# Kernel tuning notes

Measured on AMD Instinct MI355X. Metric: run time of the kernel, lower is better.

Reference implementation:

```python
"""Hybrid chunk-causal streaming-encoder trunk (interleaved token mixers).

Layer i uses token mixer (i mod 3): 0 = differential attention (NoPE, block-causal
chunk mask), 1 = S5 grouped complex-diagonal state space (ZOH, associative scan, GLU),
2 = multi-scale retention (chunkwise recurrent, rotary, per-head decay).
Every layer: x += mixer(rmsnorm(x)); x += sqrelu_mlp(rmsnorm(x)). Final rmsnorm.

Input  x: (BATCH, SEQ, D_MODEL) float32
Output  : (BATCH, SEQ, D_MODEL)
"""
import math
import jax, jax.numpy as jnp
from jax import lax

D_MODEL = 2048
BATCH = 4
SEQ = 4096
DEPTH = 4

CHUNK = 64
N_MIXERS = 3
EPS = 1e-6
DA_HEAD_DIM = 128
DA_HEADS = D_MODEL // (2 * DA_HEAD_DIM)
DA_VALUE_DIM = 2 * DA_HEAD_DIM
Q_BLOCK = 128
S5_GROUP = 16
S5_GROUPS = D_MODEL // S5_GROUP
S5_STATE = 64
S5_DT_MIN = 0.001
S5_DT_MAX = 0.1
RET_QK_DIM = 256
RET_HEADS = D_MODEL // RET_QK_DIM
RET_V_DIM = 2 * RET_QK_DIM
ROPE_BASE = 10000.0
D_FF = 4 * D_MODEL
N_A = (DEPTH + N_MIXERS - 1) // N_MIXERS
N_B = (DEPTH + N_MIXERS - 2) // N_MIXERS
N_C = DEPTH // N_MIXERS


F32 = jnp.float32


def rmsnorm(x, g):
    xf = x.astype(F32)
    y = xf * lax.rsqrt(jnp.mean(xf * xf, axis=-1, keepdims=True) + EPS)
    return (y * g.astype(F32)).astype(x.dtype)


def rotary(t, pos):
    half = t.shape[-1] // 2
    inv = 1.0 / (ROPE_BASE ** jnp.linspace(0.0, 1.0, half, dtype=F32))
    ang = pos[:, None] * inv[None, :]
    cos = jnp.cos(ang)[None, :, None, :]
    sin = jnp.sin(ang)[None, :, None, :]
    t1, t2 = t[..., :half], t[..., half:]
    return jnp.concatenate([t1 * cos - t2 * sin, t1 * sin + t2 * cos], axis=-1)


def diff_attention(h, w_in, lam_p, subln_g, w_out, lambda_init):
    B, S, D = h.shape
    q, k, v = jnp.split(h @ w_in, 3, axis=-1)
    q = q.reshape(B, S, DA_HEADS, 2, DA_HEAD_DIM).astype(F32) * DA_HEAD_DIM ** -0.5
    k = k.reshape(B, S, DA_HEADS, 2, DA_HEAD_DIM).astype(F32)
    v = v.reshape(B, S, DA_HEADS, DA_VALUE_DIM).astype(F32)
    lp = lam_p.astype(F32)
    lam = jnp.exp(jnp.sum(lp[0] * lp[1])) - jnp.exp(jnp.sum(lp[2] * lp[3])) + lambda_init
    n_blk = S // Q_BLOCK
    k_chunk = jnp.arange(S) // CHUNK
    q_blocks = q.reshape(B, n_blk, Q_BLOCK, DA_HEADS, 2, DA_HEAD_DIM).swapaxes(0, 1)

    def block(args):
        qb, bi = args
        q_chunk = (bi * Q_BLOCK + jnp.arange(Q_BLOCK)) // CHUNK
        mask = k_chunk[None, :] <= q_chunk[:, None]
        s = jnp.einsum('bqhtd,bkhtd->bhtqk', qb, k)
        p = jax.nn.softmax(jnp.where(mask, s, -jnp.inf), axis=-1)
        pd = p[:, :, 0] - lam * p[:, :, 1]
        return jnp.einsum('bhqk,bkhe->bqhe', pd, v)

    o = lax.map(block, (q_blocks, jnp.arange(n_blk)))
    o = o.swapaxes(0, 1).reshape(B, S, DA_HEADS, DA_VALUE_DIM)
    o = o * lax.rsqrt(jnp.mean(o * o, axis=-1, keepdims=True) + EPS)
    o = o * subln_g.astype(F32) * (1.0 - lambda_init)
    return o.reshape(B, S, D).astype(h.dtype) @ w_out


def _scan_combine(first, second):
    a1r, a1i, b1r, b1i = first
    a2r, a2i, b2r, b2i = second
    ar = a2r * a1r - a2i * a1i
    ai = a2r * a1i + a2i * a1r
    br = a2r * b1r - a2i * b1i + b2r
    bi = a2r * b1i + a2i * b1r + b2i
    return (ar, ai, br, bi)


def s5_mixer(h, a_re, a_im, log_dt, b_re, b_im, c_re, c_im, d_skip, w_glu):
    B, S, D = h.shape
    lam_re = a_re.astype(F32)
    lam_im = a_im.astype(F32)
    dt = jnp.exp(log_dt.astype(F32))[:, None]
    mag = jnp.exp(lam_re * dt)
    ab_re = mag * jnp.cos(lam_im * dt)
    ab_im = mag * jnp.sin(lam_im * dt)
    den = lam_re * lam_re + lam_im * lam_im
    nr, ni = ab_re - 1.0, ab_im
    coef_re = (nr * lam_re + ni * lam_im) / den
    coef_im = (ni * lam_re - nr * lam_im) / den
    br, bim = b_re.astype(F32), b_im.astype(F32)
    bb_re = coef_re[..., None] * br - coef_im[..., None] * bim
    bb_im = coef_re[..., None] * bim + coef_im[..., None] * br
    cr, ci = c_re.astype(F32), c_im.astype(F32)
    a_seq_re = jnp.broadcast_to(ab_re, (S, S5_GROUPS, S5_STATE))
    a_seq_im = jnp.broadcast_to(ab_im, (S, S5_GROUPS, S5_STATE))
    u = h.astype(F32).reshape(B, S, S5_GROUPS, S5_GROUP)

    def per_sequence(u_s):
        bu_re = jnp.einsum('sgc,gpc->sgp', u_s, bb_re)
        bu_im = jnp.einsum('sgc,gpc->sgp', u_s, bb_im)
        _, _, x_re, x_im = lax.associative_scan(
            _scan_combine, (a_seq_re, a_seq_im, bu_re, bu_im), axis=0)
        return jnp.einsum('sgp,gcp->sgc', x_re, cr) - jnp.einsum('sgp,gcp->sgc', x_im, ci)

    y = lax.map(per_sequence, u).reshape(B, S, D)
    y = y + d_skip.astype(F32) * h.astype(F32)
    g = jax.nn.gelu(y).astype(h.dtype)
    val, gate = jnp.split(g @ w_glu, 2, axis=-1)
    return val * jax.nn.sigmoid(gate)


def retention_mixer(h, w_in, w_out):
    B, S, D = h.shape
    proj = h @ w_in
    q, k, v, g = jnp.split(proj, [D, 2 * D, 4 * D], axis=-1)
    pos = jnp.arange(S, dtype=F32)
    q = rotary(q.reshape(B, S, RET_HEADS, RET_QK_DIM).astype(F32), pos)
    k = rotary(k.reshape(B, S, RET_HEADS, RET_QK_DIM).astype(F32), pos) * RET_QK_DIM ** -0.5
    v = v.reshape(B, S, RET_HEADS, RET_V_DIM).astype(F32)
    log_gamma = jnp.log(1.0 - jnp.exp2(-5.0 - jnp.arange(RET_HEADS, dtype=F32)))
    idx = jnp.arange(CHUNK, dtype=F32)
    intra_decay = jnp.exp(log_gamma[:, None, None] * jnp.abs(idx[:, None] - idx[None, :]))
    q_decay = jnp.exp(log_gamma[None, :] * (idx[:, None] + 1.0))
    k_decay = jnp.exp(log_gamma[None, :] * (CHUNK - 1.0 - idx[:, None]))
    chunk_decay = jnp.exp(log_gamma * CHUNK)
    n_ch = S // CHUNK

    def to_chunks(t):
        return t.reshape(B, n_ch, CHUNK, *t.shape[2:]).swapaxes(0, 1)

    def step(R, inp):
        qc, kc, vc = inp
        s = jnp.einsum('bnhd,bmhd->bhnm', qc, kc) * intra_decay
        o = jnp.einsum('bhnm,bmhe->bnhe', s, vc)
        o = o + jnp.einsum('bnhd,bhde->bnhe', qc * q_decay[..., None], R)
        R = R * chunk_decay[None, :, None, None] + jnp.einsum(
            'bmhd,bmhe->bhde', kc * k_decay[..., None], vc)
        return R, o

    R0 = jnp.zeros((B, RET_HEADS, RET_QK_DIM, RET_V_DIM), F32)
    _, o = lax.scan(step, R0, (to_chunks(q), to_chunks(k), to_chunks(v)))
    o = o.swapaxes(0, 1).reshape(B, S, RET_HEADS, RET_V_DIM)
    o = o * lax.rsqrt(jnp.mean(o * o, axis=-1, keepdims=True) + EPS)
    o = (jax.nn.silu(g.astype(F32)) * o.reshape(B, S, RET_HEADS * RET_V_DIM)).astype(h.dtype)
    return o @ w_out


def sqrelu_mlp(h, w1, w2):
    a = jax.nn.relu(h @ w1)
    return (a * a) @ w2


def setup_inputs(seed: int = 0) -> dict:
    key = jax.random.key(seed)
    ks = jax.random.split(key, 24)
    D = D_MODEL

    def w(k, shape, fan_in):
        return jax.random.normal(k, shape, F32) * fan_in ** -0.5

    def gain(k, shape):
        return 1.0 + 0.02 * jax.random.normal(k, shape, F32)

    G, P, C = S5_GROUPS, S5_STATE, S5_GROUP
    return {
        "x": jax.random.normal(ks[0], (BATCH, SEQ, D), F32),
        "norm_mix": gain(ks[1], (DEPTH, D)),
        "norm_mlp": gain(ks[2], (DEPTH, D)),
        "norm_final": gain(ks[3], (D,)),
        "a_w_in": w(ks[4], (N_A, D, 3 * D), D),
        "a_lambda": 0.1 * jax.random.normal(ks[5], (N_A, 4, DA_HEAD_DIM), F32),
        "a_subln": gain(ks[6], (N_A, DA_VALUE_DIM)),
        "a_w_out": w(ks[7], (N_A, D, D), D),
        "b_a_re": -0.5 + 0.01 * jax.random.normal(ks[8], (N_B, G, P), F32),
        "b_a_im": jnp.pi * jnp.arange(P, dtype=F32)[None, None, :]
                  + 0.01 * jax.random.normal(ks[9], (N_B, G, P), F32),
        "b_log_dt": jax.random.uniform(ks[10], (N_B, G), F32,
                                       math.log(S5_DT_MIN), math.log(S5_DT_MAX)),
        "b_b_re": w(ks[11], (N_B, G, P, C), 2 * C),
        "b_b_im": w(ks[12], (N_B, G, P, C), 2 * C),
        "b_c_re": w(ks[13], (N_B, G, C, P), 2 * P),
        "b_c_im": w(ks[14], (N_B, G, C, P), 2 * P),
        "b_d": jax.random.normal(ks[15], (N_B, D), F32),
        "b_w_glu": w(ks[16], (N_B, D, 2 * D), D),
        "c_w_in": w(ks[17], (N_C, D, 6 * D), D),
        "c_w_out": w(ks[18], (N_C, 2 * D, D), 2 * D),
        "mlp_w1": w(ks[19], (DEPTH, D, D_FF), D),
        "mlp_w2": w(ks[20], (DEPTH, D_FF, D), D_FF),
    }


def reference(x, norm_mix, norm_mlp, norm_final, a_w_in, a_lambda, a_subln, a_w_out,
              b_a_re, b_a_im, b_log_dt, b_b_re, b_b_im, b_c_re, b_c_im, b_d, b_w_glu,
              c_w_in, c_w_out, mlp_w1, mlp_w2):
    for i in range(DEPTH):
        kind = i % N_MIXERS
        j = i // N_MIXERS
        h = rmsnorm(x, norm_mix[i])
        if kind == 0:
            lambda_init = 0.8 - 0.6 * math.exp(-0.3 * i)
            mix = diff_attention(h, a_w_in[j], a_lambda[j], a_subln[j], a_w_out[j], lambda_init)
        elif kind == 1:
            mix = s5_mixer(h, b_a_re[j], b_a_im[j], b_log_dt[j], b_b_re[j], b_b_im[j],
                           b_c_re[j], b_c_im[j], b_d[j], b_w_glu[j])
        else:
            mix = retention_mixer(h, c_w_in[j], c_w_out[j])
        x = x + mix
        x = x + sqrelu_mlp(rmsnorm(x, norm_mlp[i]), mlp_w1[i], mlp_w2[i])
    return rmsnorm(x, norm_final)
```

## Files before the change

### kernel.hip

```cpp
#include <hip/hip_runtime.h>
#include <hip/hip_cooperative_groups.h>
#include <cstdio>
#include <cstdint>
namespace cg = cooperative_groups;

#define LAS __attribute__((address_space(3)))
typedef unsigned short bf16_t;
typedef short bf16x8 __attribute__((ext_vector_type(8)));
typedef short s16x4 __attribute__((ext_vector_type(4)));
typedef float f32x4 __attribute__((ext_vector_type(4)));
typedef float f32x2 __attribute__((ext_vector_type(2)));
typedef float f32x16 __attribute__((ext_vector_type(16)));
typedef unsigned u32x4 __attribute__((ext_vector_type(4)));
typedef unsigned u32x2 __attribute__((ext_vector_type(2)));

constexpr int T_ = 16384, D_ = 2048, S_ = 4096;
constexpr float EPS_ = 1e-6f;
constexpr int LDS_BYTES = 156672;

constexpr size_t SZ_A_IN = 6144ull * 2048 * 2, SZ_A_OUT = 2048ull * 2048 * 2, SZ_W1 = 8192ull * 2048 * 2;
constexpr size_t OFF_WT_A_IN = 0;
constexpr size_t OFF_WT_A_OUT = OFF_WT_A_IN + 2 * SZ_A_IN;
constexpr size_t OFF_WT_GLU = OFF_WT_A_OUT + 2 * SZ_A_OUT;
constexpr size_t OFF_WT_C_IN = OFF_WT_GLU + 4096ull * 2048 * 2;
constexpr size_t OFF_WT_C_OUT = OFF_WT_C_IN + 12288ull * 2048 * 2;
constexpr size_t OFF_WT_W1 = OFF_WT_C_OUT + 2048ull * 4096 * 2;
constexpr size_t OFF_WT_W2 = OFF_WT_W1 + 4 * SZ_W1;
constexpr size_t OFF_XB = OFF_WT_W2 + 4 * SZ_W1;
constexpr size_t OFF_BIG = OFF_XB + (size_t)T_ * D_ * 2;
constexpr size_t OFF_OA = OFF_BIG + (size_t)T_ * 12288 * 2;
constexpr size_t OFF_SS = OFF_OA + (size_t)T_ * 4096 * 2;
constexpr size_t OFF_RSSQ = OFF_SS + 9ull * T_ * 4;
constexpr size_t OFF_ROT = OFF_RSSQ + (size_t)T_ * 8 * 4;
constexpr size_t OFF_S5B = OFF_ROT + 4096ull * 128 * 8;
constexpr size_t OFF_S5C = OFF_S5B + 128ull * 128 * 16 * 2;
constexpr size_t OFF_S5AB = OFF_S5C + 128ull * 16 * 128 * 2;
constexpr size_t WS_END = OFF_S5AB + 128ull * 64 * 8;
constexpr size_t OFF_SSP = WS_END;
constexpr size_t OFF_RSQP = OFF_SSP + 9ull * 32 * T_ * 4;
constexpr size_t OFF_RSFIN = OFF_RSQP + 8ull * T_ * 8 * 4;
constexpr size_t OFF_BAR = OFF_RSFIN + (size_t)T_ * 4;
constexpr size_t WS_NEED = OFF_BAR + 256;
constexpr size_t OFF_ATT_SCR = OFF_BIG + (size_t)T_ * 6144 * 2;

struct Params {
    const float* x; const float* norm_mix; const float* norm_mlp; const float* norm_final;
    const float* a_w_in; const float* a_lambda; const float* a_subln; const float* a_w_out;
    const float* b_a_re; const float* b_a_im; const float* b_log_dt; const float* b_b_re; const float* b_b_im;
    const float* b_c_re; const float* b_c_im; const float* b_d; const float* b_w_glu;
    const float* c_w_in; const float* c_w_out; const float* mlp_w1; const float* mlp_w2;
    float* out; unsigned char* ws;
};

__device__ __forceinline__ unsigned cvt_pk_bf16(float lo, float hi) { unsigned r; asm volatile("v_cvt_pk_bf16_f32 %0, %1, %2" : "=v"(r) : "v"(lo), "v"(hi)); return r; }
__device__ __forceinline__ float bf2f(unsigned short b) { return __uint_as_float(((unsigned)b) << 16); }
__device__ __forceinline__ float bflo(unsigned w) { return __uint_as_float(w << 16); }
__device__ __forceinline__ float bfhi(unsigned w) { return __uint_as_float(w & 0xffff0000u); }
__device__ __forceinline__ unsigned short f2bf(float f) { return (unsigned short)(cvt_pk_bf16(f, 0.f) & 0xffffu); }

__device__ __forceinline__ int otid() { int t = threadIdx.x; asm volatile("" : "+v"(t)); return t; }
__device__ __forceinline__ int obid() { int t = blockIdx.x; asm volatile("" : "+s"(t)); return t; }

namespace pg8 {
constexpr int BM = 256, BK = 64, HALF = 128, HTB = HALF * BK * 2, STAGE_BYTES = 8 * HTB, NXCD = 8, WGM = 8;
__device__ __forceinline__ int lds_byte(int r, int c) { const int st = (r >> 4) * 2 + (c >> 5), rr = r & 15, cc = c & 31, ob = rr * 64 + cc * 2; return st * 1024 + (ob ^ (((ob >> 9) & 1) << 5)); }
__device__ __forceinline__ void stage_rc(int b, int& R, int& C) { const int st = b / 1024, sb = b % 1024, swz = sb ^ (((sb >> 9) & 1) << 5); R = (st >> 1) * 16 + swz / 64; C = (st & 1) * 32 + (swz % 64) / 2; }
struct Unit { int pm, pn; };
struct Gemm { const bf16_t* A; const bf16_t* Bt; int M, N, K; };
struct StaticOrder {
    int nM, nN, nwg, G, c;
    __device__ void init(int M, int N, int G_, int c_) { nM = M / BM; nN = N / BM; nwg = nM * nN; G = G_; c = c_; }
    __device__ bool next(int i, Unit& u) const {
        const long L = (long)i * G + c; if (L >= nwg) return false;
        int wgid = (int)L; { const int q = nwg / NXCD, r = nwg % NXCD, xcd = wgid % NXCD, off = wgid / NXCD; wgid = (xcd < r ? xcd * (q + 1) : r * (q + 1) + (xcd - r) * q) + off; }
        const int nig = WGM * nN, gid = wgid / nig, fm = gid * WGM, gsz = (nM - fm) < WGM ? (nM - fm) : WGM;
// ... 2 lines not shown
};

#define GAS __attribute__((address_space(1)))
struct EpiBf {
    bf16_t* O; int ldc; const float* ss; int mode; const f32x2* rot;
    __device__ __forceinline__ void operator()(const f32x4 (&acc)[2][2][4][2], const Unit& u, int wr, int wc, int fr, int fq) const {
        const int row0 = u.pm * BM + wr * 64 + fr, colt = u.pn * BM + wc * 32 + 8 * fq;
        int sub = 0;
        if (mode == 1) sub = 1;
        else if (mode == 2) { sub = u.pn < 8 ? 2 : (u.pn < 16 ? 3 : (u.pn < 32 ? 0 : 4)); }
        const GAS float* ssg = (const GAS float*)ss + (size_t)(fq * 8) * T_ + row0;
        float rs8[8];
#pragma unroll
        for (int r = 0; r < 8; ++r) { float a = 0.f;
#pragma unroll
            for (int sl = 0; sl < 8; ++sl) a += ssg[(size_t)sl * T_ + (r >> 2) * HALF + (r & 3) * 16];
            rs8[r] = a; }
#pragma unroll
        for (int r = 0; r < 8; ++r) { float a = rs8[r]; a += __shfl_xor(a, 16); a += __shfl_xor(a, 32); rs8[r] = rsqrtf(a * (1.0f / D_) + EPS_); }
        GAS bf16_t* Og = (GAS bf16_t*)O;
        if (sub == 2 || sub == 3) {
            const GAS f32x2* rotg = (const GAS f32x2*)rot + wc * 32 + 8 * fq;
#pragma unroll
            for (int ai = 0; ai < 2; ++ai) {
                f32x2 cs[4][2][4];
#pragma unroll
                for (int m = 0; m < 4; ++m) { const int row = row0 + ai * HALF + m * 16; const GAS f32x2* rp = rotg + (size_t)(row & (S_ - 1)) * 128;
#pragma unroll
                    for (int n = 0; n < 2; ++n)
#pragma unroll
                        for (int j = 0; j < 4; ++j) cs[m][n][j] = rp[n * 4 + j]; }
#pragma unroll
                for (int m = 0; m < 4; ++m) { const int row = row0 + ai * HALF + m * 16;
                    const float ksc = (sub == 3) ? 0.0625f * rs8[ai * 4 + m] : rs8[ai * 4 + m];
                    GAS bf16_t* rowp = Og + (size_t)row * ldc + colt;
                    u32x4 w1, w2;
#pragma unroll
                    for (int n = 0; n < 2; ++n) {
                        const f32x4 t1 = acc[ai][0][m][n] * ksc, t2 = acc[ai][1][m][n] * ksc;
                        f32x4 o1, o2;
#pragma unroll
                        for (int j = 0; j < 4; ++j) { const f32x2 c2 = cs[m][n][j]; o1[j] = t1[j] * c2.x - t2[j] * c2.y; o2[j] = t1[j] * c2.y + t2[j] * c2.x; }
                        w1[2 * n] = cvt_pk_bf16(o1[0], o1[1]); w1[2 * n + 1] = cvt_pk_bf16(o1[2], o1[3]); w2[2 * n] = cvt_pk_bf16(o2[0], o2[1]); w2[2 * n + 1] = cvt_pk_bf16(o2[2], o2[3]);
                    }
                    *(GAS u32x4*)(rowp) = w1; *(GAS u32x4*)(rowp + HALF) = w2;
                }
            }
        } else {
#pragma unroll
            for (int ai = 0; ai < 2; ++ai)
#pragma unroll
                for (int m = 0; m < 4; ++m) {
                    const int row = row0 + ai * HALF + m * 16;
                    const float rs = rs8[ai * 4 + m];
                    GAS bf16_t* rowp = Og + (size_t)row * ldc + colt;
#pragma unroll
                    for (int bj = 0; bj < 2; ++bj) {
                        u32x4 w;
#pragma unroll
                        for (int n = 0; n < 2; ++n) {
                            f32x4 v = acc[ai][bj][m][n] * rs;
                            if (sub == 1) {
#pragma unroll
                                for (int j = 0; j < 4; ++j) { const float r = fmaxf(v[j], 0.f); v[j] = r * r; }
                            } else if (sub == 4) {
#pragma unroll
                                for (int j = 0; j < 4; ++j) v[j] = v[j] / (1.0f + __expf(-v[j]));
// ... 349 lines not shown
#pragma unroll
        for (int jj = 0; jj < 4; ++jj) ldsw[(nl + jj) * 65 + kpair] = cvt_pk_bf16(r.va[i][jj] * r.ga[i], r.vb[i][jj] * r.gb[i]); }
    __syncthreads();
    int nbase = n0;
    if (j.glu) { const int bj = n0 >> 11, pn = (n0 & 2047) >> 7; nbase = 256 * pn + 128 * bj; }
#pragma unroll
    for (int i = 0; i < 4; ++i) { const int n = (tid >> 4) + 32 * i, k8 = tid & 15;
        u32x4 w; w.x = ldsw[n * 65 + k8 * 4 + 0]; w.y = ldsw[n * 65 + k8 * 4 + 1]; w.z = ldsw[n * 65 + k8 * 4 + 2]; w.w = ldsw[n * 65 + k8 * 4 + 3];
        const int c5 = n & 31, np = (n & ~31) | (16 * ((c5 >> 2) & 1) + 4 * (c5 >> 3) + (c5 & 3));
        *(u32x4*)(j.Wt + (size_t)(nbase + np) * j.K + k0 + k8 * 8) = w; }
}

__device__ __forceinline__ void prep_phase(const Params& p, unsigned char* shm) {
    const int tid = otid(), bid = obid(), G = gridDim.x;
    unsigned char* ws = p.ws;
    {
        ConvJob jc = conv_decode(p, ws, bid); ConvRegs rc; conv_load(jc, rc, tid);
#pragma unroll 1
        for (int t = bid; t < 12800; t += G) {
            ConvJob jn = jc; ConvRegs rn = rc;
            if (t + G < 12800) { jn = conv_decode(p, ws, t + G); conv_load(jn, rn, tid); }
            conv_store(jc, rc, tid, (unsigned*)shm);
            jc = jn; rc = rn;
        }
    }
    {
        float* ss = (float*)(ws + OFF_SSP); bf16_t* xb = (bf16_t*)(ws + OFF_XB);
        const int wid = tid >> 6, lane = tid & 63;
        for (int row = bid * 8 + wid; row < T_; row += G * 8) {
            const float* xr = p.x + (size_t)row * D_; float sq = 0.f;
#pragma unroll
            for (int i = 0; i < 8; ++i) { const f32x4 v = *(const f32x4*)(xr + (i * 64 + lane) * 4);
                sq += v[0] * v[0] + v[1] * v[1] + v[2] * v[2] + v[3] * v[3];
                u32x2 w; w.x = cvt_pk_bf16(v[0], v[1]); w.y = cvt_pk_bf16(v[2], v[3]);
                *(u32x2*)(xb + (size_t)row * D_ + (i * 64 + lane) * 4) = w; }
#pragma unroll
            for (int o = 32; o > 0; o >>= 1) sq += __shfl_xor(sq, o);
            if (lane < 32) ss[(size_t)lane * T_ + row] = (lane == 0) ? sq : 0.f;
        }
        for (int i = bid * 512 + tid; i < 32 * T_; i += G * 512) ss[(size_t)3 * 32 * T_ + i] = 0.f;
        float* rssq = (float*)(ws + OFF_RSQP);
        for (int i = bid * 512 + tid; i < 64 * T_; i += G * 512) rssq[i] = 0.f;
    }
    {
        f32x2* rot = (f32x2*)(ws + OFF_ROT);
        for (int i = bid * 512 + tid; i < 4096 * 128; i += G * 512) {
            const int pos = i >> 7, j = i & 127;
            const double inv = exp(-9.210340371976184 * ((double)j / 127.0));
            float s, c; sincos_red((double)pos * inv, s, c);
            f32x2 v; v.x = c; v.y = s; rot[i] = v;
        }
    }
    {
        bf16_t* Bm = (bf16_t*)(ws + OFF_S5B); bf16_t* Cm = (bf16_t*)(ws + OFF_S5C); f32x2* AB = (f32x2*)(ws + OFF_S5AB);
        const float* gmix = p.norm_mix + 1 * D_;
        for (int i = bid * 512 + tid; i < 128 * 64; i += G * 512) {
            const int g = i >> 6, pp = i & 63;
            const float lre = p.b_a_re[i], lim = p.b_a_im[i];
            const float dt = __expf(p.b_log_dt[g]);
            const float mag = __expf(lre * dt);
            float sn, cs; sincos_red((double)lim * (double)dt, sn, cs);
            const float abr = mag * cs, abi = mag * sn;
            const float den = lre * lre + lim * lim;
            const float nr = abr - 1.0f, ni = abi;
            const float cr_ = (nr * lre + ni * lim) / den, ci_ = (ni * lre - nr * lim) / den;
            f32x2 ab; ab.x = abr; ab.y = abi; AB[i] = ab;
#pragma unroll
            for (int c = 0; c < 16; ++c) {
                const float br = p.b_b_re[(size_t)i * 16 + c], bi = p.b_b_im[(size_t)i * 16 + c];
                const float gm = gmix[g * 16 + c];
                Bm[((size_t)g * 128 + pp) * 16 + c] = f2bf((cr_ * br - ci_ * bi) * gm);
                Bm[((size_t)g * 128 + 64 + pp) * 16 + c] = f2bf((cr_ * bi + ci_ * br) * gm);
                Cm[((size_t)g * 16 + c) * 128 + pp] = f2bf(p.b_c_re[((size_t)g * 16 + c) * 64 + pp]);
                Cm[((size_t)g * 16 + c) * 128 + 64 + pp] = f2bf(-p.b_c_im[((size_t)g * 16 + c) * 64 + pp]);
            }
        }
    }
}

__device__ __forceinline__ void attn_phase(const Params& p, int j, float lambda_init, unsigned char* shm) {
    const int tid = otid(), wid = __builtin_amdgcn_readfirstlane(tid >> 6), lane = tid & 63, r32 = lane & 31, hi = lane >> 5;
    const bf16_t* qkv = (const bf16_t*)(p.ws + OFF_BIG);
    bf16_t* oa = (bf16_t*)(p.ws + OFF_OA);
    float* scr = (float*)(p.ws + OFF_ATT_SCR) + (size_t)obid() * 2 * 32768;
    float lam;
    { const float* lp = p.a_lambda + (size_t)j * 512;
      float a = lp[lane] * lp[128 + lane] + lp[64 + lane] * lp[192 + lane];
      float b = lp[256 + lane] * lp[384 + lane] + lp[320 + lane] * lp[448 + lane];
#pragma unroll
      for (int o = 32; o > 0; o >>= 1) { a += __shfl_xor(a, o); b += __shfl_xor(b, o); }
      lam = __expf(a) - __expf(b) + lambda_init; lam = __uint_as_float(__builtin_amdgcn_readfirstlane(__float_as_uint(lam))); }
    const float* sub = p.a_subln + (size_t)j * 256;
    const int c = obid(); const int xcd = c & 7, jj = c >> 3;
    const int bh = xcd * 4 + (jj >> 3), pi = jj & 7;
    const int b = bh >> 3, h = bh & 7;
#pragma unroll 1
    for (int it = 0; it < 2; ++it) {
        const int qb = it == 0 ? (15 - pi) : pi;
        const int NT = 4 * qb + 4, ntw = 4 * qb + (wid >> 1) + 1;
        const size_t tok0 = (size_t)b * S_ + (size_t)qb * 256;
        f32x16 o[4];
#pragma unroll 1
        for (int ps = 0; ps < 4; ++ps) {
            const int e = ps >> 1, t = ps & 1;
            float* sc = scr + e * 32768;
            att::attn_body(qkv + tok0 * 6144 + h * 256 + t * 128, qkv + (size_t)b * S_ * 6144 + 2048 + h * 256 + t * 128,
                           qkv + (size_t)b * S_ * 6144 + 4096 + h * 256 + e * 128, NT, ntw, (char*)shm, o);
            if (t == 0) {
#pragma unroll
                for (int d = 0; d < 4; ++d)
#pragma unroll
                    for (int r = 0; r < 16; ++r) sc[tid * 64 + d * 16 + r] = o[d][r];
            } else {
#pragma unroll
                for (int d = 0; d < 4; ++d)
#pragma unroll
                    for (int r = 0; r < 16; ++r) { const float cv = sc[tid * 64 + d * 16 + r] - lam * o[d][r]; o[d][r] = cv; if (e == 0) sc[tid * 64 + d * 16 + r] = cv; }
            }
        }
        float ssq[16];
#pragma unroll
        for (int r = 0; r < 16; ++r) { float s = 0.f;
#pragma unroll
            for (int d = 0; d < 4; ++d) { const float c0 = scr[tid * 64 + d * 16 + r]; s += c0 * c0 + o[d][r] * o[d][r]; }
#pragma unroll
            for (int of = 16; of > 0; of >>= 1) s += __shfl_xor(s, of);
            ssq[r] = rsqrtf(s * (1.0f / 256.0f) + EPS_) * (1.0f - lambda_init); }
#pragma unroll
        for (int r = 0; r < 16; ++r) {
            const size_t row = tok0 + wid * 32 + att::crow(r, hi);
            bf16_t* op = oa + row * D_ + h * 256;
#pragma unroll
            for (int d = 0; d < 4; ++d) {
                const int col = d * 32 + r32;
                op[col] = f2bf(scr[tid * 64 + d * 16 + r] * ssq[r] * sub[col]);
                op[128 + col] = f2bf(o[d][r] * ssq[r] * sub[128 + col]);
            }
        }
    }
}

template <bool FINAL>
__device__ __forceinline__ void s5_phase(const Params& p, unsigned char* shm) {
    const int tid = otid(), wid = tid >> 6, lane = tid & 63, r32 = lane & 31, hi = lane >> 5, fr = lane & 15, fq = lane >> 4;
    const bf16_t* xb = (const bf16_t*)(p.ws + OFF_XB);
    const float* ss = (const float*)(p.ws + OFF_SSP) + (size_t)2 * 32 * T_;
    float* rsfin = (float*)(p.ws + OFF_RSFIN);
    const bf16_t* Bm = (const bf16_t*)(p.ws + OFF_S5B); const bf16_t* Cm = (const bf16_t*)(p.ws + OFF_S5C); const f32x2* AB = (const f32x2*)(p.ws + OFF_S5AB);
    f32x2* E = (f32x2*)(p.ws + OFF_BIG);
    bf16_t* gl = (bf16_t*)(p.ws + OFF_OA);
    bf16_t* Xs = (bf16_t*)shm + wid * (32 * 136);
    const float* gmix = p.norm_mix + D_; const float* dsk = p.b_d;
    for (int it = obid(); it < 4096; it += gridDim.x) {
        const int goct = it & 15, chunk = (it >> 4) & 63, b = it >> 10;
        const int g = goct * 8 + wid; const int pp = r32 + 32 * hi;
        const size_t t0 = (size_t)b * S_ + chunk * 64;
        const f32x2 ab = AB[g * 64 + pp];
        bf16x8 bfr[4];
#pragma unroll
        for (int nb = 0; nb < 4; ++nb) bfr[nb] = *(const bf16x8*)(Bm + ((size_t)g * 128 + nb * 32 + r32) * 16 + hi * 8);
        float xr = 0.f, xi = 0.f;
        bf16x8 cfr[4]; float gm4[4], ds4[4];
        if (FINAL) {
            float pr = ab.x, pi_ = ab.y;
#pragma unroll
            for (int s = 0; s < 6; ++s) { const float nr = pr * pr - pi_ * pi_, ni = 2.f * pr * pi_; pr = nr; pi_ = ni; }
            const f32x2* Ep = E + ((size_t)(b * 128 + g) * 64) * 64 + pp;
            for (int c2 = 0; c2 < chunk; ++c2) { const f32x2 e = Ep[(size_t)c2 * 64];
                const float nr = pr * xr - pi_ * xi + e.x, ni = pr * xi + pi_ * xr + e.y; xr = nr; xi = ni; }
#pragma unroll
            for (int ks = 0; ks < 4; ++ks) cfr[ks] = *(const bf16x8*)(Cm + ((size_t)g * 16 + fr) * 128 + ks * 32 + fq * 8);
#pragma unroll
            for (int jx = 0; jx < 4; ++jx) { gm4[jx] = gmix[g * 16 + 4 * fq + jx]; ds4[jx] = dsk[g * 16 + 4 * fq + jx]; }
        }
#pragma unroll
        for (int half = 0; half < 2; ++half) {
            const size_t trow = t0 + half * 32 + r32;
            float rs;
            if (FINAL) rs = rsfin[trow];
            else { float ssum = 0.f;
#pragma unroll 8
                for (int sl = 0; sl < 32; ++sl) ssum += ss[(size_t)sl * T_ + trow];
                rs = rsqrtf(ssum * (1.0f / D_) + EPS_); if (goct == 0 && hi == 0 && wid == 0) rsfin[trow] = rs; }
            const u32x4 raw = *(const u32x4*)(xb + trow * D_ + g * 16 + hi * 8);
            u32x4 sc4;
            sc4.x = cvt_pk_bf16(bflo(raw.x) * rs, bfhi(raw.x) * rs); sc4.y = cvt_pk_bf16(bflo(raw.y) * rs, bfhi(raw.y) * rs);
            sc4.z = cvt_pk_bf16(bflo(raw.z) * rs, bfhi(raw.z) * rs); sc4.w = cvt_pk_bf16(bflo(raw.w) * rs, bfhi(raw.w) * rs);
            const bf16x8 afr = *reinterpret_cast<const bf16x8*>(&sc4);
            f32x16 c0 = __builtin_amdgcn_mfma_f32_32x32x16_bf16(afr, bfr[0], f32x16{}, 0, 0, 0);
            f32x16 c1 = __builtin_amdgcn_mfma_f32_32x32x16_bf16(afr, bfr[1], f32x16{}, 0, 0, 0);
            f32x16 c2 = __builtin_amdgcn_mfma_f32_32x32x16_bf16(afr, bfr[2], f32x16{}, 0, 0, 0);
            f32x16 c3 = __builtin_amdgcn_mfma_f32_32x32x16_bf16(afr, bfr[3], f32x16{}, 0, 0, 0);
#pragma unroll
            for (int i = 0; i < 16; ++i) {
                auto r0 = __builtin_amdgcn_permlane32_swap(__float_as_uint(c0[i]), __float_as_uint(c1[i]), false, false);
                c0[i] = __uint_as_float(r0[0]); c1[i] = __uint_as_float(r0[1]);
                auto r1 = __builtin_amdgcn_permlane32_swap(__float_as_uint(c2[i]), __float_as_uint(c3[i]), false, false);
                c2[i] = __uint_as_float(r1[0]); c3[i] = __uint_as_float(r1[1]);
            }
#pragma unroll
            for (int t = 0; t < 32; ++t) {
                const int q = t >> 3, s = t & 7, idx = 4 * q + (s & 3);
                const float bur = (s < 4) ? c0[idx] : c1[idx], bui = (s < 4) ? c2[idx] : c3[idx];
                const float nr = ab.x * xr - ab.y * xi + bur, ni = ab.x * xi + ab.y * xr + bui;
                xr = nr; xi = ni;
                if (FINAL) { Xs[t * 136 + pp] = f2bf(xr); Xs[t * 136 + 64 + pp] = f2bf(xi); }
            }
            if (FINAL) {
                asm volatile("s_waitcnt lgkmcnt(0)" ::: "memory");
#pragma unroll
                for (int m = 0; m < 2; ++m) {
                    f32x4 acc = {0.f, 0.f, 0.f, 0.f};
#pragma unroll
                    for (int ks = 0; ks < 4; ++ks) {
                        const bf16x8 xf = *(const bf16x8*)(Xs + (m * 16 + fr) * 136 + ks * 32 + fq * 8);
                        acc = __builtin_amdgcn_mfma_f32_16x16x32_bf16(cfr[ks], xf, acc, 0, 0, 0);
                    }
                    const size_t tr2 = t0 + half * 32 + m * 16 + fr;
                    const float rs2 = rsfin[tr2];
                    const u32x2 hx = *(const u32x2*)(xb + tr2 * D_ + g * 16 + 4 * fq);
                    const float h0 = bflo(hx.x) * rs2 * gm4[0], h1 = bfhi(hx.x) * rs2 * gm4[1], h2 = bflo(hx.y) * rs2 * gm4[2], h3 = bfhi(hx.y) * rs2 * gm4[3];
                    const float y0 = gelu_tanh(acc[0] + ds4[0] * h0), y1 = gelu_tanh(acc[1] + ds4[1] * h1), y2 = gelu_tanh(acc[2] + ds4[2] * h2), y3 = gelu_tanh(acc[3] + ds4[3] * h3);
                    u32x2 w; w.x = cvt_pk_bf16(y0, y1); w.y = cvt_pk_bf16(y2, y3);
                    *(u32x2*)(gl + tr2 * D_ + g * 16 + 4 * fq) = w;
                }
                asm volatile("s_waitcnt lgkmcnt(0)" ::: "memory");
            }
        }
        if (!FINAL) { f32x2 e; e.x = xr; e.y = xi; E[((size_t)(b * 128 + g) * 64 + chunk) * 64 + pp] = e; }
    }
}

__device__ __forceinline__ void ret_phase(const Params& p, unsigned char* shm, float* rssq) {
    const int tid = otid(), wid = tid >> 6, lane = tid & 63, fr = lane & 15, fq = lane >> 4;
    const bf16_t* ret = (const bf16_t*)(p.ws + OFF_BIG);
    bf16_t* ao = (bf16_t*)(p.ws + OFF_OA);
    constexpr int QS = 264, TS = 72;
    bf16_t* Qs = (bf16_t*)shm; bf16_t* Ks = Qs + 64 * QS; bf16_t* KTs = Ks + 64 * QS; bf16_t* VTs = KTs + 256 * TS; bf16_t* Ss = VTs + 64 * TS; bf16_t* RTs = Ss + 64 * TS;
    const int c = obid(); const int xcd = c & 7, jj = c >> 3;
    const int bh = xcd * 4 + (jj >> 3), sl = jj & 7;
    const int b = bh >> 3, h = bh & 7;
    const float lg = logf(1.0f - exp2f(-5.0f - (float)h));
    const float cdec = __expf(lg * 64.0f);
    const float kdec = __expf(lg * (float)(63 - lane));
    const int mi = wid >> 1, ni0 = 2 * (wid & 1);
    const float qdec = __expf(lg * (float)(16 * mi + fr + 1));
    float idec[2][4];
#pragma unroll
    for (int t = 0; t < 2; ++t)
#pragma unroll
        for (int j = 0; j < 4; ++j) { const int n = 16 * mi + fr, m = 16 * (ni0 + t) + 4 * fq + j; idec[t][j] = __expf(lg * fabsf((float)(n - m))); }
    f32x4 R[4][2];
#pragma unroll
    for (int a = 0; a < 4; ++a)
#pragma unroll
        for (int d = 0; d < 2; ++d) R[a][d] = (f32x4){0.f, 0.f, 0.f, 0.f};
    const size_t tokb = (size_t)b * S_;
    const bf16_t* qsrc = ret + (tokb + lane) * 12288 + h * 256 + wid * 32;
    const bf16_t* ksrc = qsrc + 2048;
    const bf16_t* vsrc = ret + (tokb + lane) * 12288 + 4096 + h * 512 + sl * 64 + wid * 8;
    u32x4 pq[4], pk[4], pv;
#pragma unroll
    for (int j = 0; j < 4; ++j) { pq[j] = *(const u32x4*)(qsrc + j * 8); pk[j] = *(const u32x4*)(ksrc + j * 8); }
    pv = *(const u32x4*)vsrc;
    for (int ch = 0; ch < 64; ++ch) {
        __syncthreads();
#pragma unroll
        for (int j = 0; j < 4; ++j) {
            *(u32x4*)(Qs + lane * QS + wid * 32 + j * 8) = pq[j];
            *(u32x4*)(Ks + lane * QS + wid * 32 + j * 8) = pk[j];
            const unsigned kw[4] = {pk[j].x, pk[j].y, pk[j].z, pk[j].w};
#pragma unroll
            for (int i = 0; i < 4; ++i) {
                KTs[(wid * 32 + j * 8 + 2 * i) * TS + lane] = f2bf(bflo(kw[i]) * kdec);
                KTs[(wid * 32 + j * 8 + 2 * i + 1) * TS + lane] = f2bf(bfhi(kw[i]) * kdec);
            }
        }
        { const unsigned vw[4] = {pv.x, pv.y, pv.z, pv.w};
#pragma unroll
          for (int i = 0; i < 4; ++i) { VTs[(wid * 8 + 2 * i) * TS + lane] = (bf16_t)(vw[i] & 0xffffu); VTs[(wid * 8 + 2 * i + 1) * TS + lane] = (bf16_t)(vw[i] >> 16); } }
#pragma unroll
        for (int ei = 0; ei < 4; ++ei)
#pragma unroll
            for (int di = 0; di < 2; ++di) { u32x2 w; w.x = cvt_pk_bf16(R[ei][di][0], R[ei][di][1]); w.y = cvt_pk_bf16(R[ei][di][2], R[ei][di][3]);
                *(u32x2*)(RTs + (16 * ei + fr) * QS + wid * 32 + 16 * di + 4 * fq) = w; }
        if (ch + 1 < 64) {
            const size_t adv = (size_t)(ch + 1) * 64 * 12288;
#pragma unroll
            for (int j = 0; j < 4; ++j) { pq[j] = *(const u32x4*)(qsrc + adv + j * 8); pk[j] = *(const u32x4*)(ksrc + adv + j * 8); }
            pv = *(const u32x4*)(vsrc + adv);
        }
        __syncthreads();
        {
            f32x4 sacc[2] = {{0.f, 0.f, 0.f, 0.f}, {0.f, 0.f, 0.f, 0.f}};
#pragma unroll
            for (int ks = 0; ks < 8; ++ks) {
                const bf16x8 af = *(const bf16x8*)(Qs + (16 * mi + fr) * QS + ks * 32 + fq * 8);
#pragma unroll
                for (int t = 0; t < 2; ++t) { const bf16x8 bf = *(const bf16x8*)(Ks + (16 * (ni0 + t) + fr) * QS + ks * 32 + fq * 8);
                    sacc[t] = __builtin_amdgcn_mfma_f32_16x16x32_bf16(bf, af, sacc[t], 0, 0, 0); }
            }
#pragma unroll
            for (int t = 0; t < 2; ++t) { u32x2 w; w.x = cvt_pk_bf16(sacc[t][0] * idec[t][0], sacc[t][1] * idec[t][1]); w.y = cvt_pk_bf16(sacc[t][2] * idec[t][2], sacc[t][3] * idec[t][3]);
                *(u32x2*)(Ss + (16 * mi + fr) * TS + 16 * (ni0 + t) + 4 * fq) = w; }
        }
        __syncthreads();
        {
            f32x4 oi[2] = {{0.f, 0.f, 0.f, 0.f}, {0.f, 0.f, 0.f, 0.f}}, oc[2] = {{0.f, 0.f, 0.f, 0.f}, {0.f, 0.f, 0.f, 0.f}};
#pragma unroll
            for (int ks = 0; ks < 2; ++ks) {
                const bf16x8 af = *(const bf16x8*)(Ss + (16 * mi + fr) * TS + ks * 32 + fq * 8);
#pragma unroll
                for (int t = 0; t < 2; ++t) { const bf16x8 bf = *(const bf16x8*)(VTs + (16 * (ni0 + t) + fr) * TS + ks * 32 + fq * 8);
                    oi[t] = __builtin_amdgcn_mfma_f32_16x16x32_bf16(bf, af, oi[t], 0, 0, 0); }
            }
#pragma unroll
            for (int ks = 0; ks < 8; ++ks) {
                const bf16x8 af = *(const bf16x8*)(Qs + (16 * mi + fr) * QS + ks * 32 + fq * 8);
#pragma unroll
                for (int t = 0; t < 2; ++t) { const bf16x8 bf = *(const bf16x8*)(RTs + (16 * (ni0 + t) + fr) * QS + ks * 32 + fq * 8);
                    oc[t] = __builtin_amdgcn_mfma_f32_16x16x32_bf16(bf, af, oc[t], 0, 0, 0); }
            }
            const size_t tok = tokb + (size_t)ch * 64 + 16 * mi + fr;
            float sq = 0.f;
#pragma unroll
            for (int t = 0; t < 2; ++t) {
                const int e = sl * 64 + 16 * (ni0 + t) + 4 * fq;
                const u32x2 gw = *(const u32x2*)(ret + tok * 12288 + 8192 + h * 512 + e);
                f32x4 ov = oi[t] + oc[t] * qdec;
                sq += ov[0] * ov[0] + ov[1] * ov[1] + ov[2] * ov[2] + ov[3] * ov[3];
                u32x2 w; w.x = cvt_pk_bf16(ov[0] * bflo(gw.x), ov[1] * bfhi(gw.x)); w.y = cvt_pk_bf16(ov[2] * bflo(gw.y), ov[3] * bfhi(gw.y));
                *(u32x2*)(ao + tok * 4096 + h * 512 + e) = w;
            }
            sq += __shfl_xor(sq, 16); sq += __shfl_xor(sq, 32);
            if (fq == 0) atomicAdd(rssq + (size_t)(sl * 4 + mi) * 0 + (size_t)sl * (T_ * 8) + tok * 8 + h, sq);
        }
#pragma unroll
        for (int ei = 0; ei < 4; ++ei)
#pragma unroll
            for (int di = 0; di < 2; ++di) R[ei][di] *= cdec;
#pragma unroll
        for (int ks = 0; ks < 2; ++ks) {
            bf16x8 bfk[2];
#pragma unroll
            for (int di = 0; di < 2; ++di) bfk[di] = *(const bf16x8*)(KTs + (wid * 32 + 16 * di + fr) * TS + ks * 32 + fq * 8);
#pragma unroll
            for (int ei = 0; ei < 4; ++ei) { const bf16x8 af = *(const bf16x8*)(VTs + (16 * ei + fr) * TS + ks * 32 + fq * 8);
#pragma unroll
                for (int di = 0; di < 2; ++di) R[ei][di] = __builtin_amdgcn_mfma_f32_16x16x32_bf16(bfk[di], af, R[ei][di], 0, 0, 0); }
        }
    }
}

__device__ __forceinline__ void ret2_phase(const Params& p) {
    bf16_t* ao = (bf16_t*)(p.ws + OFF_OA); const float* rssq = (const float*)(p.ws + OFF_RSQP);
    const size_t nvec = (size_t)T_ * 4096 / 8;
    for (size_t i = (size_t)obid() * 512 + otid(); i < nvec; i += (size_t)gridDim.x * 512) {
        const size_t t = i >> 9; const int hh = (int)((i & 511) >> 6);
        float rsum = 0.f;
#pragma unroll
        for (int sl = 0; sl < 8; ++sl) rsum += rssq[(size_t)sl * (T_ * 8) + t * 8 + hh];
        const float rs = rsqrtf(rsum * (1.0f / 512.0f) + EPS_);
        u32x4 w = *(u32x4*)(ao + i * 8);
        w.x = cvt_pk_bf16(bflo(w.x) * rs, bfhi(w.x) * rs); w.y = cvt_pk_bf16(bflo(w.y) * rs, bfhi(w.y) * rs);
        w.z = cvt_pk_bf16(bflo(w.z) * rs, bfhi(w.z) * rs); w.w = cvt_pk_bf16(bflo(w.w) * rs, bfhi(w.w) * rs);
        *(u32x4*)(ao + i * 8) = w;
    }
}

__device__ __forceinline__ void final_phase(const Params& p) {
    const float* ss = (const float*)(p.ws + OFF_SSP) + (size_t)8 * 32 * T_;
    const int tid = otid();
    const f32x4 g = *(const f32x4*)(p.norm_final + tid * 4);
    for (int row = obid(); row < T_; row += gridDim.x) {
        float ssum = ss[(size_t)(tid & 31) * T_ + row];
#pragma unroll
        for (int o = 16; o > 0; o >>= 1) ssum += __shfl_xor(ssum, o);
        const float rs = rsqrtf(ssum * (1.0f / D_) + EPS_);
        f32x4 v = *(f32x4*)(p.out + (size_t)row * D_ + tid * 4);
        v = v * rs * g;
        *(f32x4*)(p.out + (size_t)row * D_ + tid * 4) = v;
    }
}

enum { OP_PREP = 0, OP_A_IN, OP_ATTN, OP_A_OUT, OP_S5A, OP_S5C, OP_GLU, OP_C_IN, OP_RET, OP_RET2, OP_C_OUT, OP_W1, OP_W2, OP_FINAL };
#ifndef PHMASK
#define PHMASK 0xffff
#endif
#define PHON(b) ((PHMASK >> (b)) & 1)
constexpr int NPH = 23;
__device__ const unsigned char PROG_OP[NPH] = { OP_PREP,
    OP_A_IN, OP_ATTN, OP_A_OUT, OP_W1, OP_W2,
    OP_S5A, OP_S5C, OP_GLU, OP_W1, OP_W2,
    OP_C_IN, OP_RET, OP_RET2, OP_C_OUT, OP_W1, OP_W2,
    OP_A_IN, OP_ATTN, OP_A_OUT, OP_W1, OP_W2,
    OP_FINAL };
__device__ const unsigned char PROG_LAYER[NPH] = { 0, 0, 0, 0, 0, 0, 1, 1, 1, 1, 1, 2, 2, 2, 2, 2, 2, 3, 3, 3, 3, 3, 3 };

struct GemmDesc { unsigned long long a_off, b_off; int N, K, ss_idx, mode; };
#define GD_NONE {0, 0, 0, 0, 0, 0}
#define GD_A_IN(L)  {OFF_XB, OFF_WT_A_IN + (L / 3) * SZ_A_IN, 6144, 2048, 2 * L, 0}
#define GD_A_OUT(L) {OFF_OA, OFF_WT_A_OUT + (L / 3) * SZ_A_OUT, 2048, 2048, 2 * L + 1, 0}
#define GD_W1(L)    {OFF_XB, OFF_WT_W1 + L * SZ_W1, 8192, 2048, 2 * L + 1, 1}
#define GD_W2(L)    {OFF_BIG, OFF_WT_W2 + L * SZ_W1, 2048, 8192, 2 * L + 2, 0}
#define GD_GLU(L)   {OFF_OA, OFF_WT_GLU, 4096, 2048, 2 * L + 1, 1}
#define GD_C_IN(L)  {OFF_XB, OFF_WT_C_IN, 12288, 2048, 2 * L, 2}
// ... 7 lines not shown

__device__ __forceinline__ void gsync(cg::grid_group& grid) {
    asm volatile("s_waitcnt vmcnt(0) lgkmcnt(0)" ::: "memory");
    grid.sync();
    __builtin_amdgcn_fence(__ATOMIC_ACQUIRE, "agent");
    asm volatile("s_waitcnt vmcnt(0) lgkmcnt(0)" ::: "memory");
}

__global__ void __launch_bounds__(512, 2) fwd_megakernel(Params p, int ph_lo, int ph_hi) {
    extern __shared__ __attribute__((aligned(16))) unsigned char shm[];
    cg::grid_group grid = cg::this_grid();
#ifndef DUPMASK
#define DUPMASK 0
#endif
    if (PHON(0) && ph_lo == 0) {
#pragma unroll 1
        for (int rp_ = 0; rp_ < ((DUPMASK & 1) ? 2 : 1); ++rp_) { prep_phase(p, shm); if (ph_hi > 1) gsync(grid); } }
    for (int ph = (ph_lo < 1 ? 1 : ph_lo); ph < ph_hi; ++ph) {
        const int op = PROG_OP[ph], L = PROG_LAYER[ph];
        const int nrep_ = ((DUPMASK >> op) & 1) ? 2 : 1;
#pragma unroll 1
        for (int rp_ = 0; rp_ < nrep_; ++rp_) {
        unsigned char* ws = p.ws; asm volatile("" : "+s"(ws));
        float* ssb = (float*)(ws + OFF_SSP);
        if (PHON(1) && (op == OP_A_IN || op == OP_C_IN || op == OP_W1)) {
            const GemmDesc gd = GD[ph];
            pg8::Gemm g; g.A = (const bf16_t*)(ws + gd.a_off); g.Bt = (const bf16_t*)(ws + gd.b_off); g.M = T_; g.N = gd.N; g.K = gd.K;
            pg8::EpiBf E; E.rot = (const f32x2*)(ws + OFF_ROT); E.O = (bf16_t*)(ws + OFF_BIG); E.ldc = gd.N; E.mode = gd.mode; E.ss = ssb + (size_t)gd.ss_idx * 32 * T_;
            pg8::StaticOrder S; S.init(g.M, g.N, (int)gridDim.x, obid());
            pg8::gemm_phase<pg8::EpiBf, pg8::StaticOrder>((LAS unsigned char*)shm, g, S, E);
        } else if (PHON(2) && (op == OP_A_OUT || op == OP_GLU || op == OP_C_OUT || op == OP_W2)) {
            const GemmDesc gd = GD[ph];
            pg8::Gemm g; g.A = (const bf16_t*)(ws + gd.a_off); g.Bt = (const bf16_t*)(ws + gd.b_off); g.M = T_; g.N = gd.N; g.K = gd.K;
            pg8::EpiRes E; E.xout = p.out; E.xb = (bf16_t*)(ws + OFF_XB); E.glu = gd.mode; E.xin = (ph == 3) ? p.x : (const float*)p.out; E.ssn = ssb + (size_t)gd.ss_idx * 32 * T_;
            pg8::StaticOrder S; S.init(g.M, g.N, (int)gridDim.x, obid());
            pg8::gemm_phase<pg8::EpiRes, pg8::StaticOrder>((LAS unsigned char*)shm, g, S, E);
        } else if (PHON(3) && op == OP_ATTN) {
            const float li = 0.8f - 0.6f * expf(-0.3f * (float)L);
            attn_phase(p, L / 3, li, shm);
        } else if (PHON(4) && op == OP_S5A) {
            s5_phase<false>(p, shm);
        } else if (PHON(5) && op == OP_S5C) {
            s5_phase<true>(p, shm);
        } else if (PHON(6) && op == OP_RET) {
            ret_phase(p, shm, (float*)(ws + (rp_ == 0 ? OFF_RSQP : OFF_XB)));
        } else if (PHON(7) && op == OP_RET2) {
            ret2_phase(p);
        } else if (PHON(8) && op == OP_FINAL) {
            final_phase(p);
        }
        if (ph + 1 < ph_hi || rp_ + 1 < nrep_) gsync(grid);
        }
    }
}

extern "C" void kernel_launch(void* const* d_in, const int* in_sizes, int n_in, void* d_out, int out_size, void* d_ws, size_t ws_size, hipStream_t stream) {
    static int grid_blocks = 0;
    if (grid_blocks == 0) {
        if (n_in != 21 || out_size != T_ * D_ || ws_size < WS_NEED) { fprintf(stderr, "kernel_launch: unexpected shapes n_in %d out %d ws %zu (need %zu)\n", n_in, out_size, ws_size, (size_t)WS_NEED); grid_blocks = -1; return; }
        int dev = 0, cus = 0, per_cu = 0;
        hipGetDevice(&dev);
        hipDeviceGetAttribute(&cus, hipDeviceAttributeMultiprocessorCount, dev);
        if (hipFuncSetAttribute((const void*)fwd_megakernel, hipFuncAttributeMaxDynamicSharedMemorySize, LDS_BYTES) != hipSuccess) { fprintf(stderr, "kernel_launch: hipFuncSetAttribute failed\n"); grid_blocks = -1; return; }
        hipOccupancyMaxActiveBlocksPerMultiprocessor(&per_cu, (const void*)fwd_megakernel, 512, LDS_BYTES);
        (void)hipGetLastError();
        if (per_cu < 1) per_cu = 1;
        grid_blocks = cus * 1;
// ... 19 lines not shown
```

Baseline: 10.18 ms.

## Restructure S5 scan per chunk, fold retention key decay, cache small params

Several unrelated changes are bundled. Small parameter vectors (norm gains, lambda, subln, skip weights) are copied into a packed workspace region during prep. The S5 phase now iterates per (batch, chunk) and computes the row rsqrt norms once into LDS instead of per group, and its inter-chunk recurrence is batched in groups of eight loads. The retention key decay is moved from per-element key scaling into the GEMM epilogue and the intra-chunk decay matrix, with gate loads prefetched. x is copied to out during prep so the first residual epilogue reads a uniform input. The aim is fewer redundant reductions and loads, at the cost of an extra full-tensor write in prep and more complex indexing.

```diff
diff --git a/kernel.hip b/kernel.hip
--- a/kernel.hip
+++ b/kernel.hip
@@ -40,7 +40,9 @@
 constexpr size_t OFF_RSQP = OFF_SSP + 9ull * 32 * T_ * 4;
 constexpr size_t OFF_RSFIN = OFF_RSQP + 8ull * T_ * 8 * 4;
 constexpr size_t OFF_BAR = OFF_RSFIN + (size_t)T_ * 4;
-constexpr size_t WS_NEED = OFF_BAR + 256;
+constexpr size_t OFF_PAR = OFF_BAR + 256;
+constexpr int PAR_GMIX = 0, PAR_NFINAL = 2048, PAR_LAM = 4096, PAR_SUBLN = 5120, PAR_BD = 5632, PAR_N = 7680;
+constexpr size_t WS_NEED = OFF_PAR + PAR_N * 4;
 constexpr size_t OFF_ATT_SCR = OFF_BIG + (size_t)T_ * 6144 * 2;
 
 struct Params {
@@ -109,7 +111,8 @@
                         for (int j = 0; j < 4; ++j) cs[m][n][j] = rp[n * 4 + j]; }
 #pragma unroll
                 for (int m = 0; m < 4; ++m) { const int row = row0 + ai * HALF + m * 16;
-                    const float ksc = (sub == 3) ? 0.0625f * rs8[ai * 4 + m] : rs8[ai * 4 + m];
+                    float ksc = rs8[ai * 4 + m];
+                    if (sub == 3) { const float lgam = logf(1.0f - exp2f(-5.0f - (float)(u.pn - 8))); ksc *= 0.0625f * __expf(lgam * (float)(63 - (row & 63))); }
                     GAS bf16_t* rowp = Og + (size_t)row * ldc + colt;
                     u32x4 w1, w2;
 #pragma unroll
@@ -525,6 +528,7 @@
 #pragma unroll
             for (int i = 0; i < 8; ++i) { const f32x4 v = *(const f32x4*)(xr + (i * 64 + lane) * 4);
                 sq += v[0] * v[0] + v[1] * v[1] + v[2] * v[2] + v[3] * v[3];
+                *(f32x4*)(p.out + (size_t)row * D_ + (i * 64 + lane) * 4) = v;
                 u32x2 w; w.x = cvt_pk_bf16(v[0], v[1]); w.y = cvt_pk_bf16(v[2], v[3]);
                 *(u32x2*)(xb + (size_t)row * D_ + (i * 64 + lane) * 4) = w; }
 #pragma unroll
@@ -534,6 +538,18 @@
         for (int i = bid * 512 + tid; i < 32 * T_; i += G * 512) ss[(size_t)3 * 32 * T_ + i] = 0.f;
         float* rssq = (float*)(ws + OFF_RSQP);
         for (int i = bid * 512 + tid; i < 64 * T_; i += G * 512) rssq[i] = 0.f;
+    }
+    {
+        float* par = (float*)(ws + OFF_PAR);
+        for (int i = bid * 512 + tid; i < PAR_N; i += G * 512) {
+            float v;
+            if (i < PAR_NFINAL) v = p.norm_mix[D_ + i];
+            else if (i < PAR_LAM) v = p.norm_final[i - PAR_NFINAL];
+            else if (i < PAR_SUBLN) v = p.a_lambda[i - PAR_LAM];
+            else if (i < PAR_BD) v = p.a_subln[i - PAR_SUBLN];
+            else v = p.b_d[i - PAR_BD];
+            par[i] = v;
+        }
     }
     {
         f32x2* rot = (f32x2*)(ws + OFF_ROT);
@@ -577,13 +593,13 @@
     bf16_t* oa = (bf16_t*)(p.ws + OFF_OA);
     float* scr = (float*)(p.ws + OFF_ATT_SCR) + (size_t)obid() * 2 * 32768;
     float lam;
-    { const float* lp = p.a_lambda + (size_t)j * 512;
+    { const float* lp = (const float*)(p.ws + OFF_PAR) + PAR_LAM + (size_t)j * 512;
       float a = lp[lane] * lp[128 + lane] + lp[64 + lane] * lp[192 + lane];
       float b = lp[256 + lane] * lp[384 + lane] + lp[320 + lane] * lp[448 + lane];
 #pragma unroll
       for (int o = 32; o > 0; o >>= 1) { a += __shfl_xor(a, o); b += __shfl_xor(b, o); }
       lam = __expf(a) - __expf(b) + lambda_init; lam = __uint_as_float(__builtin_amdgcn_readfirstlane(__float_as_uint(lam))); }
-    const float* sub = p.a_subln + (size_t)j * 256;
+    const float* sub = (const float*)(p.ws + OFF_PAR) + PAR_SUBLN + (size_t)j * 256;
     const int c = obid(); const int xcd = c & 7, jj = c >> 3;
     const int bh = xcd * 4 + (jj >> 3), pi = jj & 7;
     const int b = bh >> 3, h = bh & 7;
@@ -643,11 +659,29 @@
     f32x2* E = (f32x2*)(p.ws + OFF_BIG);
     bf16_t* gl = (bf16_t*)(p.ws + OFF_OA);
     bf16_t* Xs = (bf16_t*)shm + wid * (32 * 136);
-    const float* gmix = p.norm_mix + D_; const float* dsk = p.b_d;
-    for (int it = obid(); it < 4096; it += gridDim.x) {
-        const int goct = it & 15, chunk = (it >> 4) & 63, b = it >> 10;
+    const float* gmix = (const float*)(p.ws + OFF_PAR) + PAR_GMIX; const float* dsk = (const float*)(p.ws + OFF_PAR) + PAR_BD;
+    float* partL = (float*)(shm + 8 * 8704); float* rsL = partL + 512;
+#pragma unroll 1
+    for (int bc = obid(); bc < 256; bc += gridDim.x) {
+      const int chunk = bc & 63, b = bc >> 6;
+      const size_t t0 = (size_t)b * S_ + chunk * 64;
+      __syncthreads();
+      if (FINAL) { if (tid < 64) rsL[tid] = rsfin[t0 + tid]; }
+      else {
+          { const int row = tid & 63, part = tid >> 6; float a = 0.f;
+#pragma unroll
+            for (int k = 0; k < 4; ++k) a += ss[(size_t)(part * 4 + k) * T_ + t0 + row];
+            partL[part * 64 + row] = a; }
+          __syncthreads();
+          if (tid < 64) { float tot = 0.f;
+#pragma unroll
+              for (int k = 0; k < 8; ++k) tot += partL[k * 64 + tid];
+              const float r = rsqrtf(tot * (1.0f / D_) + EPS_); rsL[tid] = r; rsfin[t0 + tid] = r; }
+      }
+      __syncthreads();
+#pragma unroll 1
+      for (int goct = 0; goct < 16; ++goct) {
         const int g = goct * 8 + wid; const int pp = r32 + 32 * hi;
-        const size_t t0 = (size_t)b * S_ + chunk * 64;
         const f32x2 ab = AB[g * 64 + pp];
         bf16x8 bfr[4];
 #pragma unroll
@@ -659,8 +693,11 @@
 #pragma unroll
             for (int s = 0; s < 6; ++s) { const float nr = pr * pr - pi_ * pi_, ni = 2.f * pr * pi_; pr = nr; pi_ = ni; }
             const f32x2* Ep = E + ((size_t)(b * 128 + g) * 64) * 64 + pp;
-            for (int c2 = 0; c2 < chunk; ++c2) { const f32x2 e = Ep[(size_t)c2 * 64];
-                const float nr = pr * xr - pi_ * xi + e.x, ni = pr * xi + pi_ * xr + e.y; xr = nr; xi = ni; }
+            for (int c2 = 0; c2 < chunk; c2 += 8) { f32x2 e8[8];
+#pragma unroll
+                for (int k = 0; k < 8; ++k) { const int ci = (c2 + k) < 63 ? (c2 + k) : 63; e8[k] = Ep[(size_t)ci * 64]; }
+#pragma unroll
+                for (int k = 0; k < 8; ++k) if (c2 + k < chunk) { const float nr = pr * xr - pi_ * xi + e8[k].x, ni = pr * xi + pi_ * xr + e8[k].y; xr = nr; xi = ni; } }
 #pragma unroll
             for (int ks = 0; ks < 4; ++ks) cfr[ks] = *(const bf16x8*)(Cm + ((size_t)g * 16 + fr) * 128 + ks * 32 + fq * 8);
 #pragma unroll
@@ -669,12 +706,7 @@
 #pragma unroll
         for (int half = 0; half < 2; ++half) {
             const size_t trow = t0 + half * 32 + r32;
-            float rs;
-            if (FINAL) rs = rsfin[trow];
-            else { float ssum = 0.f;
-#pragma unroll 8
-                for (int sl = 0; sl < 32; ++sl) ssum += ss[(size_t)sl * T_ + trow];
-                rs = rsqrtf(ssum * (1.0f / D_) + EPS_); if (goct == 0 && hi == 0 && wid == 0) rsfin[trow] = rs; }
+            const float rs = rsL[half * 32 + r32];
             const u32x4 raw = *(const u32x4*)(xb + trow * D_ + g * 16 + hi * 8);
             u32x4 sc4;
             sc4.x = cvt_pk_bf16(bflo(raw.x) * rs, bfhi(raw.x) * rs); sc4.y = cvt_pk_bf16(bflo(raw.y) * rs, bfhi(raw.y) * rs);
@@ -710,7 +742,7 @@
                         acc = __builtin_amdgcn_mfma_f32_16x16x32_bf16(cfr[ks], xf, acc, 0, 0, 0);
                     }
                     const size_t tr2 = t0 + half * 32 + m * 16 + fr;
-                    const float rs2 = rsfin[tr2];
+                    const float rs2 = rsL[half * 32 + m * 16 + fr];
                     const u32x2 hx = *(const u32x2*)(xb + tr2 * D_ + g * 16 + 4 * fq);
                     const float h0 = bflo(hx.x) * rs2 * gm4[0], h1 = bfhi(hx.x) * rs2 * gm4[1], h2 = bflo(hx.y) * rs2 * gm4[2], h3 = bfhi(hx.y) * rs2 * gm4[3];
                     const float y0 = gelu_tanh(acc[0] + ds4[0] * h0), y1 = gelu_tanh(acc[1] + ds4[1] * h1), y2 = gelu_tanh(acc[2] + ds4[2] * h2), y3 = gelu_tanh(acc[3] + ds4[3] * h3);
@@ -721,6 +753,7 @@
             }
         }
         if (!FINAL) { f32x2 e; e.x = xr; e.y = xi; E[((size_t)(b * 128 + g) * 64 + chunk) * 64 + pp] = e; }
+      }
     }
 }
 
@@ -735,14 +768,13 @@
     const int b = bh >> 3, h = bh & 7;
     const float lg = logf(1.0f - exp2f(-5.0f - (float)h));
     const float cdec = __expf(lg * 64.0f);
-    const float kdec = __expf(lg * (float)(63 - lane));
     const int mi = wid >> 1, ni0 = 2 * (wid & 1);
     const float qdec = __expf(lg * (float)(16 * mi + fr + 1));
     float idec[2][4];
 #pragma unroll
     for (int t = 0; t < 2; ++t)
 #pragma unroll
-        for (int j = 0; j < 4; ++j) { const int n = 16 * mi + fr, m = 16 * (ni0 + t) + 4 * fq + j; idec[t][j] = __expf(lg * fabsf((float)(n - m))); }
+        for (int j = 0; j < 4; ++j) { const int n = 16 * mi + fr, m = 16 * (ni0 + t) + 4 * fq + j; idec[t][j] = __expf(lg * (fabsf((float)(n - m)) - (float)(63 - m))); }
     f32x4 R[4][2];
 #pragma unroll
     for (int a = 0; a < 4; ++a)
@@ -752,12 +784,15 @@
     const bf16_t* qsrc = ret + (tokb + lane) * 12288 + h * 256 + wid * 32;
     const bf16_t* ksrc = qsrc + 2048;
     const bf16_t* vsrc = ret + (tokb + lane) * 12288 + 4096 + h * 512 + sl * 64 + wid * 8;
-    u32x4 pq[4], pk[4], pv;
+    u32x4 pq[4], pk[4], pv; u32x2 pg[2], cg2[2];
+    const bf16_t* gsrc = ret + (tokb + 16 * mi + fr) * 12288 + 8192 + h * 512 + sl * 64 + 16 * ni0 + 4 * fq;
 #pragma unroll
     for (int j = 0; j < 4; ++j) { pq[j] = *(const u32x4*)(qsrc + j * 8); pk[j] = *(const u32x4*)(ksrc + j * 8); }
     pv = *(const u32x4*)vsrc;
+    pg[0] = *(const u32x2*)gsrc; pg[1] = *(const u32x2*)(gsrc + 16);
     for (int ch = 0; ch < 64; ++ch) {
         __syncthreads();
+        cg2[0] = pg[0]; cg2[1] = pg[1];
 #pragma unroll
         for (int j = 0; j < 4; ++j) {
             *(u32x4*)(Qs + lane * QS + wid * 32 + j * 8) = pq[j];
@@ -765,8 +800,8 @@
             const unsigned kw[4] = {pk[j].x, pk[j].y, pk[j].z, pk[j].w};
 #pragma unroll
             for (int i = 0; i < 4; ++i) {
-                KTs[(wid * 32 + j * 8 + 2 * i) * TS + lane] = f2bf(bflo(kw[i]) * kdec);
-                KTs[(wid * 32 + j * 8 + 2 * i + 1) * TS + lane] = f2bf(bfhi(kw[i]) * kdec);
+                KTs[(wid * 32 + j * 8 + 2 * i) * TS + lane] = (bf16_t)(kw[i] & 0xffffu);
+                KTs[(wid * 32 + j * 8 + 2 * i + 1) * TS + lane] = (bf16_t)(kw[i] >> 16);
             }
         }
         { const unsigned vw[4] = {pv.x, pv.y, pv.z, pv.w};
@@ -782,6 +817,7 @@
 #pragma unroll
             for (int j = 0; j < 4; ++j) { pq[j] = *(const u32x4*)(qsrc + adv + j * 8); pk[j] = *(const u32x4*)(ksrc + adv + j * 8); }
             pv = *(const u32x4*)(vsrc + adv);
+            pg[0] = *(const u32x2*)(gsrc + adv); pg[1] = *(const u32x2*)(gsrc + adv + 16);
         }
         __syncthreads();
         {
@@ -819,7 +855,7 @@
 #pragma unroll
             for (int t = 0; t < 2; ++t) {
                 const int e = sl * 64 + 16 * (ni0 + t) + 4 * fq;
-                const u32x2 gw = *(const u32x2*)(ret + tok * 12288 + 8192 + h * 512 + e);
+                const u32x2 gw = cg2[t];
                 f32x4 ov = oi[t] + oc[t] * qdec;
                 sq += ov[0] * ov[0] + ov[1] * ov[1] + ov[2] * ov[2] + ov[3] * ov[3];
                 u32x2 w; w.x = cvt_pk_bf16(ov[0] * bflo(gw.x), ov[1] * bfhi(gw.x)); w.y = cvt_pk_bf16(ov[2] * bflo(gw.y), ov[3] * bfhi(gw.y));
@@ -864,7 +900,7 @@
 __device__ __forceinline__ void final_phase(const Params& p) {
     const float* ss = (const float*)(p.ws + OFF_SSP) + (size_t)8 * 32 * T_;
     const int tid = otid();
-    const f32x4 g = *(const f32x4*)(p.norm_final + tid * 4);
+    const f32x4 g = *(const f32x4*)((const float*)(p.ws + OFF_PAR) + PAR_NFINAL + tid * 4);
     for (int row = obid(); row < T_; row += gridDim.x) {
         float ssum = ss[(size_t)(tid & 31) * T_ + row];
 #pragma unroll
@@ -938,7 +974,7 @@
         } else if (PHON(2) && (op == OP_A_OUT || op == OP_GLU || op == OP_C_OUT || op == OP_W2)) {
             const GemmDesc gd = GD[ph];
             pg8::Gemm g; g.A = (const bf16_t*)(ws + gd.a_off); g.Bt = (const bf16_t*)(ws + gd.b_off); g.M = T_; g.N = gd.N; g.K = gd.K;
-            pg8::EpiRes E; E.xout = p.out; E.xb = (bf16_t*)(ws + OFF_XB); E.glu = gd.mode; E.xin = (ph == 3) ? p.x : (const float*)p.out; E.ssn = ssb + (size_t)gd.ss_idx * 32 * T_;
+            pg8::EpiRes E; E.xout = p.out; E.xb = (bf16_t*)(ws + OFF_XB); E.glu = gd.mode; E.xin = p.out; E.ssn = ssb + (size_t)gd.ss_idx * 32 * T_;
             pg8::StaticOrder S; S.init(g.M, g.N, (int)gridDim.x, obid());
             pg8::gemm_phase<pg8::EpiRes, pg8::StaticOrder>((LAS unsigned char*)shm, g, S, E);
         } else if (PHON(3) && op == OP_ATTN) {
```

New measurement: 10.01 ms. Within noise of the previous version (-1.8%).
